# Performance work log

Measured on AMD Instinct MI355X. Metric: run time of the kernel, lower is better.

The kernel has to match this reference:

```python
"""Hybrid bidirectional encoder layer: parallel dilated sliding-window attention and differential attention branches merged by Griffin-style per-channel sigmoid gates, with Mamba-style SiLU gate paths, sandwich RMSNorm and adaLN conditioning.

Inputs:
  x          (BATCH, SEQ, D_MODEL) float32   residual stream
  c          (BATCH, D_MODEL) float32        per-sequence conditioning vector
  positions  (BATCH, SEQ) int32              rotary position ids
  per-layer parameters stacked on a leading DEPTH axis
Output:
  (BATCH, SEQ, D_MODEL) float32
"""
import math
import jax, jax.numpy as jnp
from jax import lax

D_MODEL = 1024
BATCH = 16
SEQ = 2048
DEPTH = 1

HEAD_DIM = 64
ROPE_THETA = 10000.0
EPS = 1e-6
NEG_INF = -1e30
DSW_WINDOWS = (128, 512, 2048)
DSW_DILATIONS = (1, 4, 16)
DSW_GROUPS = 3
DSW_HEADS_PER_GROUP = D_MODEL // 128
DSW_HEADS = DSW_GROUPS * DSW_HEADS_PER_GROUP
DSW_QKV_WIDTH = DSW_HEADS * HEAD_DIM
DSW_OUT_WIDTH = DSW_HEADS_PER_GROUP * HEAD_DIM
DIFF_HEADS = D_MODEL // (2 * HEAD_DIM)
DIFF_QK_WIDTH = DIFF_HEADS * 2 * HEAD_DIM
DIFF_V_WIDTH = DIFF_HEADS * 2 * HEAD_DIM
Q_BLOCK = 128
IN_WIDTHS = (DSW_QKV_WIDTH, DSW_QKV_WIDTH, DSW_QKV_WIDTH, DSW_OUT_WIDTH,
             DIFF_QK_WIDTH, DIFF_QK_WIDTH, DIFF_V_WIDTH, DIFF_V_WIDTH,
             2 * D_MODEL)
IN_WIDTH = sum(IN_WIDTHS)


def rms_norm(x, w):
    xf = x.astype(jnp.float32)
    y = xf * lax.rsqrt(jnp.mean(xf * xf, axis=-1, keepdims=True) + EPS)
    return (y * w.astype(jnp.float32)).astype(x.dtype)


def rope(x, positions):
    B, S = positions.shape
    half = x.shape[-1] // 2
    inv_freq = ROPE_THETA ** (-jnp.arange(half, dtype=jnp.float32) / half)
    ang = positions.astype(jnp.float32)[..., None] * inv_freq
    ang = ang.reshape((B, S) + (1,) * (x.ndim - 3) + (half,))
    cos, sin = jnp.cos(ang), jnp.sin(ang)
    xf = x.astype(jnp.float32)
    x1, x2 = xf[..., :half], xf[..., half:]
    out = jnp.concatenate([x1 * cos - x2 * sin, x2 * cos + x1 * sin], axis=-1)
    return out.astype(x.dtype)


def dilated_window_attention(q, k, v, window, dilation):
    """Bidirectional dilated sliding window: query at position p attends keys p + m*dilation,
    |m| <= window/(2*dilation). Keys are gathered by stride (residue classes mod dilation), then
    attended with banded blocks of the radius size.
    q,k,v: (B,S,H,Dh) -> out (B,S,H,Dh), log softmax denominator (B,S,H)."""
    B, S, H, Dh = q.shape
    r = window // (2 * dilation)
    L = S // dilation
    nb = -(-L // r)
    Lp = nb * r

    def to_blocks(t):
        t = t.reshape(B, L, dilation, H, Dh)
        t = jnp.pad(t, ((0, 0), (0, Lp - L), (0, 0), (0, 0), (0, 0)))
        return t.reshape(B, nb, r, dilation, H, Dh)

    def band(t):
        tp = jnp.pad(t, ((0, 0), (1, 1), (0, 0), (0, 0), (0, 0), (0, 0)))
        return jnp.concatenate([tp[:, :-2], tp[:, 1:-1], tp[:, 2:]], axis=2)

    qb = to_blocks(q)
    kw = band(to_blocks(k))
    vw = band(to_blocks(v))
    s = jnp.einsum('bnishe,bnjshe->bnshij', qb, kw).astype(jnp.float32) * (Dh ** -0.5)
    i = jnp.arange(r)[:, None]
    j = jnp.arange(3 * r)[None, :]
    lk = jnp.arange(nb)[:, None, None] * r + j[None] - r
    valid = (jnp.abs(j - r - i) <= r)[None] & (lk >= 0) & (lk < L)
    s = jnp.where(valid[None, :, None, None], s, NEG_INF)
    m = jnp.max(s, axis=-1, keepdims=True)
    p = jnp.exp(s - m)
    den = jnp.sum(p, axis=-1, keepdims=True)
    o = jnp.einsum('bnshij,bnjshe->bnishe', (p / den).astype(v.dtype), vw)
    lse = (m + jnp.log(den))[..., 0]
    o = o.reshape(B, Lp, dilation, H, Dh)[:, :L].reshape(B, S, H, Dh)
    lse = jnp.transpose(lse, (0, 1, 4, 2, 3)).reshape(B, Lp, dilation, H)[:, :L].reshape(B, S, H)
    return o, lse


def differential_attention(q, k, v, lam):
    """Dense bidirectional differential attention swept over 128-query blocks.
    q,k: (B,S,H,2,Dh); v: (B,S,H,2Dh); lam scalar -> (B,S,H,2Dh)."""
    B, S, H, _, Dh = q.shape
    nq = S // Q_BLOCK
    qblocks = jnp.moveaxis(q.reshape(B, nq, Q_BLOCK, H, 2, Dh), 1, 0)

    def one_block(qblk):
        s = jnp.einsum('bihce,bjhce->bhcij', qblk, k).astype(jnp.float32) * (Dh ** -0.5)
        p = jax.nn.softmax(s, axis=-1)
        a = p[:, :, 0] - lam * p[:, :, 1]
        return jnp.einsum('bhij,bjhe->bihe', a.astype(v.dtype), v)

    o = lax.map(one_block, qblocks)
    return jnp.moveaxis(o, 0, 1).reshape(B, S, H, 2 * Dh)


def hybrid_layer(x, c, positions, w_ada, b_ada, norm_pre, w_in, lambda_q1, lambda_k1,
                 lambda_q2, lambda_k2, diff_subln, w_proj_a, w_proj_b, w_out, norm_post,
                 lambda_init):
    B, S, D = x.shape
    mod = jax.nn.silu(c) @ w_ada + b_ada
    shift, scale, gate = jnp.split(mod, 3, axis=-1)
    h = rms_norm(x, norm_pre) * (1.0 + scale[:, None]) + shift[:, None]
    proj = h @ w_in
    points, acc = [], 0
    for wdt in IN_WIDTHS[:-1]:
        acc += wdt
        points.append(acc)
    qa, ka, va, za, qd, kd, vd, zd, gm = jnp.split(proj, points, axis=-1)

    qa = rope(qa.reshape(B, S, DSW_HEADS, HEAD_DIM), positions)
    ka = rope(ka.reshape(B, S, DSW_HEADS, HEAD_DIM), positions)
    va = va.reshape(B, S, DSW_HEADS, HEAD_DIM)
    outs, lses = [], []
    for g, (win, dil) in enumerate(zip(DSW_WINDOWS, DSW_DILATIONS)):
        sl = slice(g * DSW_HEADS_PER_GROUP, (g + 1) * DSW_HEADS_PER_GROUP)
        o_g, lse_g = dilated_window_attention(qa[:, :, sl], ka[:, :, sl], va[:, :, sl], win, dil)
        outs.append(o_g)
        lses.append(lse_g)
    alpha = jax.nn.softmax(jnp.stack(lses), axis=0)
    ya = jnp.sum(alpha[..., None] * jnp.stack(outs).astype(jnp.float32), axis=0)
    ya = ya.astype(x.dtype).reshape(B, S, DSW_OUT_WIDTH) * jax.nn.silu(za)
    pa = ya @ w_proj_a

    qd = rope(qd.reshape(B, S, DIFF_HEADS, 2, HEAD_DIM), positions)
    kd = rope(kd.reshape(B, S, DIFF_HEADS, 2, HEAD_DIM), positions)
    vd = vd.reshape(B, S, DIFF_HEADS, 2 * HEAD_DIM)
    f32 = jnp.float32
    lam = (jnp.exp(jnp.sum(lambda_q1.astype(f32) * lambda_k1.astype(f32)))
           - jnp.exp(jnp.sum(lambda_q2.astype(f32) * lambda_k2.astype(f32))) + lambda_init)
    yd = differential_attention(qd, kd, vd, lam)
    yd = rms_norm(yd, diff_subln) * (1.0 - lambda_init)
    yd = yd.reshape(B, S, DIFF_V_WIDTH) * jax.nn.silu(zd)
    pb = yd @ w_proj_b

    ga, gb = jnp.split(jax.nn.sigmoid(gm), 2, axis=-1)
    y = (ga * pa + gb * pb) @ w_out
    y = rms_norm(y, norm_post)
    return x + gate[:, None] * y


def setup_inputs(seed: int = 0) -> dict:
    key = jax.random.key(seed)
    ks = jax.random.split(key, 20)
    D = D_MODEL
    nrm = jax.random.normal
    x = nrm(ks[0], (BATCH, SEQ, D), jnp.float32)
    c = nrm(ks[1], (BATCH, D), jnp.float32)
    positions = (jnp.arange(SEQ, dtype=jnp.int32)[None, :]
                 + jax.random.randint(ks[2], (BATCH, 1), 0, 1024, dtype=jnp.int32))
    w_ada = nrm(ks[3], (DEPTH, D, 3 * D), jnp.float32) * (0.5 * D ** -0.5)
    b_ada = nrm(ks[4], (DEPTH, 3 * D), jnp.float32) * 0.02
    norm_pre = 1.0 + 0.01 * nrm(ks[5], (DEPTH, D), jnp.float32)
    w_in = nrm(ks[6], (DEPTH, D, IN_WIDTH), jnp.float32) * D ** -0.5
    lambda_q1 = nrm(ks[7], (DEPTH, HEAD_DIM), jnp.float32) * 0.1
    lambda_k1 = nrm(ks[8], (DEPTH, HEAD_DIM), jnp.float32) * 0.1
    lambda_q2 = nrm(ks[9], (DEPTH, HEAD_DIM), jnp.float32) * 0.1
    lambda_k2 = nrm(ks[10], (DEPTH, HEAD_DIM), jnp.float32) * 0.1
    diff_subln = 1.0 + 0.01 * nrm(ks[11], (DEPTH, 2 * HEAD_DIM), jnp.float32)
    w_proj_a = nrm(ks[12], (DEPTH, DSW_OUT_WIDTH, D), jnp.float32) * DSW_OUT_WIDTH ** -0.5
    w_proj_b = nrm(ks[13], (DEPTH, DIFF_V_WIDTH, D), jnp.float32) * DIFF_V_WIDTH ** -0.5
    w_out = nrm(ks[14], (DEPTH, D, D), jnp.float32) * D ** -0.5
    norm_post = 1.0 + 0.01 * nrm(ks[15], (DEPTH, D), jnp.float32)
    return {"x": x, "c": c, "positions": positions, "w_ada": w_ada, "b_ada": b_ada,
            "norm_pre": norm_pre, "w_in": w_in, "lambda_q1": lambda_q1, "lambda_k1": lambda_k1,
            "lambda_q2": lambda_q2, "lambda_k2": lambda_k2, "diff_subln": diff_subln,
            "w_proj_a": w_proj_a, "w_proj_b": w_proj_b, "w_out": w_out, "norm_post": norm_post}


def reference(x, c, positions, w_ada, b_ada, norm_pre, w_in, lambda_q1, lambda_k1,
              lambda_q2, lambda_k2, diff_subln, w_proj_a, w_proj_b, w_out, norm_post):
    for l in range(DEPTH):
        lambda_init = 0.8 - 0.6 * math.exp(-0.3 * l)
        x = hybrid_layer(x, c, positions, w_ada[l], b_ada[l], norm_pre[l], w_in[l],
                         lambda_q1[l], lambda_k1[l], lambda_q2[l], lambda_k2[l], diff_subln[l],
                         w_proj_a[l], w_proj_b[l], w_out[l], norm_post[l], lambda_init)
    return x
```

## Files before the change

### kernel.hip

```cpp
#include <hip/hip_runtime.h>
#include <hip/hip_cooperative_groups.h>
#include <cstdio>
#include <cstdint>
namespace cg = cooperative_groups;

constexpr int DM = 1024, NBATCH = 16, SEQ = 2048, MTOT = NBATCH * SEQ;
constexpr int NCHUNK = 2, MC = MTOT / NCHUNK, BPC = NBATCH / NCHUNK;
constexpr int NIN = 11264;
constexpr int C_QA = 0, C_KA = 1536, C_VA = 3072, C_ZA = 4608, C_QD = 5120, C_KD = 6144, C_VD = 7168, C_ZD = 8192, C_GA = 9216, C_GB = 10240;
constexpr int C_U = 0, C_Y = 1536;
constexpr int KCAT = 1536;
constexpr float QSCALE = 0.125f * 1.4426950408889634f;
constexpr float EPS = 1e-6f;
constexpr size_t MiB = 1u << 20;
constexpr size_t WS_MODP = 0;
constexpr size_t WS_LAM = 800 * 1024;
constexpr size_t WS_ROWSS = 832 * 1024;
constexpr size_t WS_BAR = 960 * 1024;
constexpr size_t WS_TAB = 1 * MiB;
constexpr size_t WS_WIN = 9 * MiB;
constexpr size_t WS_WCAT = 31 * MiB;
constexpr size_t WS_WOUT = 34 * MiB;
constexpr size_t WS_LSE = 36 * MiB;
constexpr size_t WS_H = 38 * MiB;
constexpr size_t WS_ACAT = 102 * MiB;
constexpr size_t WS_PROJ = 150 * MiB;
constexpr size_t WS_END = 502 * MiB;
constexpr int LDS_BYTES = 147456;
constexpr int NWAVES = 8;

#define LAS __attribute__((address_space(3)))
typedef unsigned short bf16_t;
typedef short bf16x8 __attribute__((ext_vector_type(8)));
typedef short s16x4 __attribute__((ext_vector_type(4)));
typedef float f32x4 __attribute__((ext_vector_type(4)));
typedef float f32x2 __attribute__((ext_vector_type(2)));
typedef float f32x16 __attribute__((ext_vector_type(16)));
typedef unsigned u32x4 __attribute__((ext_vector_type(4)));
typedef unsigned u32x2 __attribute__((ext_vector_type(2)));
typedef __bf16 bf16x2_t __attribute__((ext_vector_type(2)));
__device__ __forceinline__ unsigned cvtpk(float lo, float hi) { f32x2 v = {lo, hi}; bf16x2_t b = __builtin_convertvector(v, bf16x2_t); return __builtin_bit_cast(unsigned, b); }
// ... 116 lines not shown
            PG8_STAGE(PG8_SB(0, 1), b2 + hstepB, voffB);
            PG8_WAIT_V(6); PG8_BAR; PG8_MMA(1, 1, At, B1); PG8_BAR;
            PG8_LDB(B0, 1, 0); PG8_SCHED; PG8_LDA(At, 1, 0); PG8_STAGE(PG8_SA(0, 1), a2 + hstepA, voffA);
            PG8_WAIT_L(8); PG8_BAR; PG8_WAIT_L(0); PG8_MMA(0, 0, At, B0); PG8_BAR; PG8_SCHED;
            PG8_LDB(B1, 1, 1); PG8_STAGE(PG8_SB(1, 0), b3, voffB);
            PG8_BAR; PG8_WAIT_L(0); PG8_MMA(0, 1, At, B1); PG8_BAR;
            PG8_LDA(At, 1, 1); PG8_STAGE(PG8_SA(1, 0), a3, voffA);
            PG8_BAR; PG8_WAIT_L(0); PG8_MMA(1, 0, At, B0); PG8_BAR; PG8_SCHED;
            PG8_STAGE(PG8_SB(1, 1), b3 + hstepB, voffB);
            PG8_WAIT_V(6); PG8_BAR; PG8_MMA(1, 1, At, B1); PG8_BAR;
            }
        }
        if constexpr (NSEG == 2) { if (seg == 0) E.mid(acc, cur, wr, wc, fr, fq); }
        }
        if constexpr (ALIGN_EPI) { if (wr == 0) PG8_BAR; }
        if constexpr (!Epi::AFTER_DRAIN) { E(acc, cur, wr, wc, fr, fq); S.done(cur); }
        if (!has_next) break;
#pragma unroll
        for (int a = 0; a < 2; ++a)
#pragma unroll
            for (int b = 0; b < 2; ++b)
#pragma unroll
                for (int m = 0; m < 4; ++m)
#pragma unroll
                    for (int n = 0; n < 2; ++n) acc[a][b][m][n] = (f32x4){0.f, 0.f, 0.f, 0.f};
        cur = nxt; cA = nA; cB = nB; ++ui;
        if constexpr (ALIGN_EPI) { if (wr == 1) PG8_BAR; }
    }
    PG8_WAIT_V(0);
    if constexpr (!ALIGN_EPI) { if (wr == 0) PG8_BAR; }
    PG8_BAR;
// ... 1 lines not shown
#undef PG8_SA
#undef PG8_SB
#undef PG8_STAGE
#undef PG8_LDA
#undef PG8_LDB
#undef PG8_MMA
#undef PG8_WAIT_V
#undef PG8_WAIT_L
#undef PG8_BAR
#undef PG8_SCHED
}
}

namespace pg8 {
struct EpiIn {
    static constexpr bool PERM = true, AFTER_DRAIN = false; static constexpr int MID_T = 0;
    bf16_t* P; const float* tab;
    __device__ __forceinline__ void operator()(const f32x4 (&acc)[2][2][4][2], const Unit& u, int wr, int wc, int fr, int fq) const {
        const int pn = u.pn;
        int mode;
        if (pn < 6) mode = 1; else if (pn < 12) mode = 2; else if (pn < 18) mode = 0; else if (pn < 20) mode = 3; else if (pn < 24) mode = 1;
        else if (pn < 28) mode = 2; else if (pn < 32) mode = 0; else if (pn < 36) mode = 3; else mode = 4;
        int row0 = u.pm * BM + wr * 64 + fr, col0 = pn * BM + wc * 32 + 8 * fq;
        asm volatile("" : "+v"(row0), "+v"(col0));
#pragma unroll
        for (int ai = 0; ai < 2; ++ai)
#pragma unroll
            for (int m = 0; m < 4; ++m) {
                const int row = row0 + ai * HALF + m * 16;
                bf16_t* rowp = P + (size_t)row * NIN + col0;
#pragma unroll
                for (int bj = 0; bj < 2; ++bj) {
                    f32x4 v0 = acc[ai][bj][m][0], v1 = acc[ai][bj][m][1];
                    if (mode == 1 || mode == 2) {
                        const int f0 = ((col0 + bj * HALF) & 63) >> 1;
                        const float* tp = tab + ((size_t)row * 32 + f0) * 2;
                        const f32x4 c0 = *(const f32x4*)tp, c1 = *(const f32x4*)(tp + 4);
                        const float sc = (mode == 1) ? QSCALE : 1.0f;
                        f32x4 o0, o1;
                        o0[0] = (v0[0] * c0[0] - v0[1] * c0[1]) * sc; o0[1] = (v0[1] * c0[0] + v0[0] * c0[1]) * sc;
                        o0[2] = (v0[2] * c0[2] - v0[3] * c0[3]) * sc; o0[3] = (v0[3] * c0[2] + v0[2] * c0[3]) * sc;
                        o1[0] = (v1[0] * c1[0] - v1[1] * c1[1]) * sc; o1[1] = (v1[1] * c1[0] + v1[0] * c1[1]) * sc;
                        o1[2] = (v1[2] * c1[2] - v1[3] * c1[3]) * sc; o1[3] = (v1[3] * c1[2] + v1[2] * c1[3]) * sc;
                        v0 = o0; v1 = o1;
                    } else if (mode == 3) {
#pragma unroll
                        for (int e = 0; e < 4; ++e) { v0[e] = siluf_(v0[e]); v1[e] = siluf_(v1[e]); }
                    } else if (mode == 4) {
#pragma unroll
                        for (int e = 0; e < 4; ++e) { v0[e] = sigmoidf_(v0[e]); v1[e] = sigmoidf_(v1[e]); }
                    }
                    u32x4 w; w.x = cvtpk(v0[0], v0[1]); w.y = cvtpk(v0[2], v0[3]); w.z = cvtpk(v1[0], v1[1]); w.w = cvtpk(v1[2], v1[3]);
                    *(u32x4*)(rowp + bj * HALF) = w;
                }
            }
    }
};
struct EpiU {
    static constexpr bool PERM = true, AFTER_DRAIN = false; static constexpr int MID_T = 8;
    bf16_t* P;
    __device__ __forceinline__ void mid(f32x4 (&acc)[2][2][4][2], const Unit& u, int wr, int wc, int fr, int fq) const {
        int row0 = u.pm * BM + wr * 64 + fr, col0 = u.pn * BM + wc * 32 + 8 * fq;
        asm volatile("" : "+v"(row0), "+v"(col0));
#pragma unroll
        for (int ai = 0; ai < 2; ++ai)
#pragma unroll
            for (int m = 0; m < 4; ++m) {
                const bf16_t* rowp = P + (size_t)(row0 + ai * HALF + m * 16) * NIN + col0;
#pragma unroll
                for (int bj = 0; bj < 2; ++bj) {
                    const u32x4 a = *(const u32x4*)(rowp + C_GA + bj * HALF), b = *(const u32x4*)(rowp + C_GB + bj * HALF);
                    f32x4 r0, r1;
                    r0[0] = bflo(a.x) * frcp(bflo(b.x)); r0[1] = bfhi(a.x) * frcp(bfhi(b.x)); r0[2] = bflo(a.y) * frcp(bflo(b.y)); r0[3] = bfhi(a.y) * frcp(bfhi(b.y));
                    r1[0] = bflo(a.z) * frcp(bflo(b.z)); r1[1] = bfhi(a.z) * frcp(bfhi(b.z)); r1[2] = bflo(a.w) * frcp(bflo(b.w)); r1[3] = bfhi(a.w) * frcp(bfhi(b.w));
                    acc[ai][bj][m][0] *= r0; acc[ai][bj][m][1] *= r1;
                }
                if (m == 3) asm volatile("" ::: "memory");
            }
    }
    __device__ __forceinline__ void operator()(const f32x4 (&acc)[2][2][4][2], const Unit& u, int wr, int wc, int fr, int fq) const {
        int row0 = u.pm * BM + wr * 64 + fr, col0 = u.pn * BM + wc * 32 + 8 * fq;
        asm volatile("" : "+v"(row0), "+v"(col0));
#pragma unroll
        for (int ai = 0; ai < 2; ++ai)
#pragma unroll
            for (int m = 0; m < 4; ++m) {
                bf16_t* rowp = P + (size_t)(row0 + ai * HALF + m * 16) * NIN + col0;
#pragma unroll
                for (int bj = 0; bj < 2; ++bj) {
                    const u32x4 b = *(const u32x4*)(rowp + C_GB + bj * HALF);
                    const f32x4 v0 = acc[ai][bj][m][0], v1 = acc[ai][bj][m][1];
                    u32x4 w; w.x = cvtpk(v0[0] * bflo(b.x), v0[1] * bfhi(b.x)); w.y = cvtpk(v0[2] * bflo(b.y), v0[3] * bfhi(b.y));
                    w.z = cvtpk(v1[0] * bflo(b.z), v1[1] * bfhi(b.z)); w.w = cvtpk(v1[2] * bflo(b.w), v1[3] * bfhi(b.w));
                    *(u32x4*)(rowp + C_U + bj * HALF) = w;
                }
                if (m == 3) asm volatile("" ::: "memory");
            }
    }
};
struct EpiY {
    static constexpr bool PERM = true, AFTER_DRAIN = false; static constexpr int MID_T = 0;
    bf16_t* Y; float* rowss;
    __device__ __forceinline__ void operator()(const f32x4 (&acc)[2][2][4][2], const Unit& u, int wr, int wc, int fr, int fq) const {
        int row0 = u.pm * BM + wr * 64 + fr, col0 = u.pn * BM + wc * 32 + 8 * fq;
        asm volatile("" : "+v"(row0), "+v"(col0));
#pragma unroll
        for (int ai = 0; ai < 2; ++ai)
#pragma unroll
            for (int m = 0; m < 4; ++m) {
                const int row = row0 + ai * HALF + m * 16;
                bf16_t* rowp = Y + (size_t)row * KCAT + col0;
                float ss = 0.f;
#pragma unroll
                for (int bj = 0; bj < 2; ++bj) {
                    const f32x4 v0 = acc[ai][bj][m][0], v1 = acc[ai][bj][m][1];
                    ss += (v0[0] * v0[0] + v0[1] * v0[1]) + (v0[2] * v0[2] + v0[3] * v0[3]) + (v1[0] * v1[0] + v1[1] * v1[1]) + (v1[2] * v1[2] + v1[3] * v1[3]);
// ... 1 lines not shown
                    *(u32x4*)(rowp + bj * HALF) = w;
                }
                ss += __shfl_xor(ss, 16); ss += __shfl_xor(ss, 32);
                if (fq == 0) atomicAdd(rowss + row, ss);
            }
    }
};
}

__device__ __forceinline__ float wave_sum(float v) {
#pragma unroll
    for (int o = 1; o < 64; o <<= 1) v += __shfl_xor(v, o);
    return v;
}
__device__ __forceinline__ int win_dest_row(int n) {
    const bool rope = (n < C_VA) || (n >= C_QD && n < C_VD);
    if (!rope) return n;
    const int j = n & 63;
    return (n - j) + 2 * (j & 31) + (j >> 5);
}
template <bool PERMROWS>
__device__ __forceinline__ void transpose_item(const float* W, int N, bf16_t* WT, int ldk, int koff, LAS float* scr, int item, int lane) {
    const int nblk = N / 32, kb = item / nblk, nb = item % nblk, k0 = 64 * kb, n0 = 32 * nb;
#pragma unroll 8
    for (int i = 0; i < 32; ++i) { const int kk = 2 * i + (lane >> 5); scr[kk * 33 + (lane & 31)] = W[(size_t)(k0 + kk) * N + n0 + (lane & 31)]; }
    asm volatile("s_waitcnt lgkmcnt(0)" ::: "memory");
    const int c = lane & 7;
#pragma unroll
    for (int j = 0; j < 4; ++j) { const int n = (lane >> 3) + 8 * j; const LAS float* s = scr + (8 * c) * 33 + n;
        u32x4 o; o.x = cvtpk(s[0 * 33], s[1 * 33]); o.y = cvtpk(s[2 * 33], s[3 * 33]); o.z = cvtpk(s[4 * 33], s[5 * 33]); o.w = cvtpk(s[6 * 33], s[7 * 33]);
        const int dr = PERMROWS ? win_dest_row(n0 + n) : (n0 + n);
// ... 54 lines not shown
        __syncthreads();
    }
    {
        const int gt = vcu * 512 + tid, NGT = G * 512;
        float* rowss = (float*)(ws + WS_ROWSS);
        for (int e = gt; e < MTOT; e += NGT) rowss[e] = 0.f;
        if (vcu == 0 && wave == 0) {
            const float* q1 = (const float*)a.in[7]; const float* k1 = (const float*)a.in[8]; const float* q2 = (const float*)a.in[9]; const float* k2 = (const float*)a.in[10];
            const float s1 = wave_sum(q1[lane] * k1[lane]), s2 = wave_sum(q2[lane] * k2[lane]);
            if (lane == 0) *(float*)(ws + WS_LAM) = expf(s1) - expf(s2) + 0.2f;
        }
    }
}
__device__ __forceinline__ void p0b_weights(const Args& a, LAS unsigned char* lds, int vcu, int G) {
    int tid_ = threadIdx.x; asm volatile("" : "+v"(tid_)); const int tid = tid_, lane = tid & 63, wave = __builtin_amdgcn_readfirstlane(tid >> 6);
    const int* pos = (const int*)a.in[2];
    const float* w_in = (const float*)a.in[6];
    const float* w_pa = (const float*)a.in[12]; const float* w_pb = (const float*)a.in[13]; const float* w_out = (const float*)a.in[14];
    unsigned char* ws = a.ws;
    const int gw = vcu * NWAVES + wave, NGW = G * NWAVES;
    {
        LAS float* scr = (LAS float*)(lds + wave * 16384);
        constexpr int I_IN = (DM / 64) * (NIN / 32), I_A = (512 / 64) * (DM / 32), I_B = (DM / 64) * (DM / 32), I_O = I_B;
        bf16_t* WinT = (bf16_t*)(ws + WS_WIN); bf16_t* WcatT = (bf16_t*)(ws + WS_WCAT); bf16_t* WoutT = (bf16_t*)(ws + WS_WOUT);
        for (int it = gw; it < I_IN + I_A + I_B + I_O; it += NGW) {
            int r = it;
            if (r < I_IN) { transpose_item<true>(w_in, NIN, WinT, DM, 0, scr, r, lane); continue; } r -= I_IN;
            if (r < I_A) { transpose_item<false>(w_pa, DM, WcatT, KCAT, 0, scr, r, lane); continue; } r -= I_A;
            if (r < I_B) { transpose_item<false>(w_pb, DM, WcatT, KCAT, 512, scr, r, lane); continue; } r -= I_B;
            transpose_item<false>(w_out, DM, WoutT, DM, 0, scr, r, lane);
        }
    }
    {
        float* tab = (float*)(ws + WS_TAB);
        const int gt = vcu * 512 + tid, NGT = G * 512;
        for (int e = gt; e < MTOT * 32; e += NGT) {
            const int tok = e >> 5, f = e & 31;
            const float inv = exp2f(-(float)f * (13.287712379549449f / 32.0f));
            const float ang = (float)pos[tok] * inv;
            float s, cs; sincos_d((double)ang, s, cs);
            *(f32x2*)(tab + (size_t)e * 2) = (f32x2){cs, s};
        }
    }
}

__device__ __forceinline__ float mod_at(const float* modp, const float* b_ada, int b, int n) {
    float s = b_ada[n];
#pragma unroll
    for (int kq = 0; kq < 4; ++kq) s += modp[((size_t)kq * 16 + b) * 3072 + n];
    return s;
}
__device__ __forceinline__ void p1_h(const Args& a, int vcu, int G) {
    int tid_ = threadIdx.x; asm volatile("" : "+v"(tid_)); const int tid = tid_, lane = tid & 63, wave = __builtin_amdgcn_readfirstlane(tid >> 6);
    const float* x = (const float*)a.in[0]; const float* b_ada = (const float*)a.in[4]; const float* norm_pre = (const float*)a.in[5];
    const float* modp = (const float*)(a.ws + WS_MODP); bf16_t* H = (bf16_t*)(a.ws + WS_H);
    const int gw = vcu * NWAVES + wave, NGW = G * NWAVES;
    for (int grp = gw; grp < MTOT / 16; grp += NGW) {
        const int row0 = grp * 16, b = row0 / SEQ;
// ... 44 lines not shown
#define MFMA32(a, b, c) __builtin_amdgcn_mfma_f32_32x32x16_bf16((a), (b), (c), 0, 0, 0)
__device__ __forceinline__ int crow(int i, int hh) { return (i & 3) + 8 * (i >> 2) + 4 * hh; }
__device__ __forceinline__ bf16x8 pack8(const f32x16& x, int s) {
    u32x4 p; p.x = cvtpk(x[8 * s], x[8 * s + 1]); p.y = cvtpk(x[8 * s + 2], x[8 * s + 3]); p.z = cvtpk(x[8 * s + 4], x[8 * s + 5]); p.w = cvtpk(x[8 * s + 6], x[8 * s + 7]);
    return __builtin_bit_cast(bf16x8, p);
}
#define SBAR() __builtin_amdgcn_sched_barrier(0)
__device__ __forceinline__ float xmax32(float v) { auto rr = __builtin_amdgcn_permlane32_swap(__float_as_uint(v), __float_as_uint(v), false, false); return fmaxf(__uint_as_float(rr[0]), __uint_as_float(rr[1])); }
__device__ __forceinline__ float xsum32(float v) { auto rr = __builtin_amdgcn_permlane32_swap(__float_as_uint(v), __float_as_uint(v), false, false); return __uint_as_float(rr[0]) + __uint_as_float(rr[1]); }
__device__ __forceinline__ bf16x8 cat4(s16x4 lo, s16x4 hi) { return (bf16x8){lo[0], lo[1], lo[2], lo[3], hi[0], hi[1], hi[2], hi[3]}; }

__device__ __forceinline__ void dsw_task(LAS unsigned char* wl, bf16_t* P, float* lse, int bl, int g, int hd, int sres, int n, int lane) {
    const int r = lane & 31, hh = lane >> 5, dsh = 2 * g, L = SEQ >> dsh, hc = (g * 8 + hd) * 64, l0 = n * 32;
    const size_t rowbase = (size_t)bl * SEQ;
    const int tokq = ((l0 + r) << dsh) + sres;
    bf16_t* qrow = P + (rowbase + tokq) * NIN + C_QA + hc;
    bf16x8 qf[4];
#pragma unroll
    for (int s = 0; s < 4; ++s) qf[s] = *(const bf16x8*)(qrow + 16 * s + 8 * hh);
    u32x4 vreg[3][4];
#pragma unroll
    for (int kb = 0; kb < 3; ++kb)
#pragma unroll
        for (int pc = 0; pc < 4; ++pc) { int lk = l0 - 64 + 32 * kb + 16 * (pc & 1) + (lane >> 2); lk = lk < 0 ? 0 : (lk >= L ? L - 1 : lk);
            vreg[kb][pc] = *(const u32x4*)(P + (rowbase + ((lk << dsh) + sres)) * NIN + C_VA + hc + (pc >> 1) * 32 + (lane & 3) * 8); }
    f32x16 S[5];
#pragma unroll
    for (int kb = 0; kb < 5; ++kb) {
        int lk = l0 - 64 + 32 * kb + r; lk = lk < 0 ? 0 : (lk >= L ? L - 1 : lk);
        const bf16_t* krow = P + (rowbase + ((lk << dsh) + sres)) * NIN + C_KA + hc + 8 * hh;
        bf16x8 kf[4];
#pragma unroll
        for (int s = 0; s < 4; ++s) kf[s] = *(const bf16x8*)(krow + 16 * s);
        f32x16 acc = {};
#pragma unroll
        for (int s = 0; s < 4; ++s) acc = MFMA32(kf[s], qf[s], acc);
        S[kb] = acc;
    }
#pragma unroll
    for (int kb = 0; kb < 3; ++kb)
#pragma unroll
        for (int pc = 0; pc < 4; ++pc) *(LAS u32x4*)(wl + kb * 4096 + pc * 1024 + lane * 16) = vreg[kb][pc];
#pragma unroll
    for (int kb = 3; kb < 5; ++kb)
#pragma unroll
        for (int pc = 0; pc < 4; ++pc) { int lk = l0 - 64 + 32 * kb + 16 * (pc & 1) + (lane >> 2); lk = lk < 0 ? 0 : (lk >= L ? L - 1 : lk);
            vreg[kb - 3][pc] = *(const u32x4*)(P + (rowbase + ((lk << dsh) + sres)) * NIN + C_VA + hc + (pc >> 1) * 32 + (lane & 3) * 8); }
    const int lq = l0 + r;
    float mx = -1e30f;
#pragma unroll
    for (int kb = 0; kb < 5; ++kb)
#pragma unroll
        for (int i = 0; i < 16; ++i) { const int lk = l0 - 64 + 32 * kb + crow(i, hh); const int d = lk - lq;
            const bool valid = (lk >= 0) && (lk < L) && (d <= 64) && (d >= -64);
            const float v = valid ? S[kb][i] : -1e30f; S[kb][i] = v; mx = fmaxf(mx, v); }
    mx = fmaxf(mx, __shfl_xor(mx, 32));
    float sum = 0.f;
#pragma unroll
    for (int kb = 0; kb < 5; ++kb)
#pragma unroll
        for (int i = 0; i < 16; ++i) { const float p = fexp2(S[kb][i] - mx); S[kb][i] = p; sum += p; }
    sum += __shfl_xor(sum, 32);
// ... 34 lines not shown
    const int t0 = rq * 512;
#pragma unroll 1
    for (int g = 0; g < 3; ++g) {
        const int dil = 1 << (2 * g);
#pragma unroll 1
        for (int jj = 0; jj < 2; ++jj) { const int j = wave + 8 * jj; dsw_task(wl, P, lse, bl, g, hd, j % dil, (t0 / (32 * dil)) + j / dil, lane); }
    }
    __syncthreads();
    const size_t rowbase = (size_t)bl * SEQ + t0;
#pragma unroll 1
    for (int it = 0; it < 8; ++it) {
        const size_t row = rowbase + (tid >> 3) + 64 * it; const int piece = tid & 7;
        const float* lp = lse + row * 24 + hd;
        const float l0 = lp[0], l1 = lp[8], l2 = lp[16], mx = fmaxf(l0, fmaxf(l1, l2));
        float a0 = fexp2(l0 - mx), a1 = fexp2(l1 - mx), a2 = fexp2(l2 - mx); const float inv = 1.0f / (a0 + a1 + a2); a0 *= inv; a1 *= inv; a2 *= inv;
        const bf16_t* pr = P + row * NIN;
        const u32x4 o0 = *(const u32x4*)(pr + C_QA + hd * 64 + piece * 8), o1 = *(const u32x4*)(pr + C_QA + (8 + hd) * 64 + piece * 8), o2 = *(const u32x4*)(pr + C_QA + (16 + hd) * 64 + piece * 8);
        const u32x4 z = *(const u32x4*)(pr + C_ZA + hd * 64 + piece * 8);
        u32x4 w;
#define MRG(f) w.f = cvtpk((a0 * bflo(o0.f) + a1 * bflo(o1.f) + a2 * bflo(o2.f)) * bflo(z.f), (a0 * bfhi(o0.f) + a1 * bfhi(o1.f) + a2 * bfhi(o2.f)) * bfhi(z.f))
        MRG(x); MRG(y); MRG(z); MRG(w);
#undef MRG
        *(u32x4*)(Acat + row * KCAT + hd * 64 + piece * 8) = w;
    }
    __syncthreads();
}

constexpr float DIFF_THR = 6.0f;
__device__ __forceinline__ void diff_unit(LAS unsigned char* lds, const bf16_t* P, bf16_t* Acat, const float* subln, float lam, int bl, int h, int qb) {
    int tid_ = threadIdx.x; asm volatile("" : "+v"(tid_)); const int tid = tid_, lane = tid & 63, wave = __builtin_amdgcn_readfirstlane(tid >> 6);
    const int r = lane & 31, hh = lane >> 5, c = wave & 1, qi = wave >> 1;
    const size_t rowbase = (size_t)bl * SEQ;
    const size_t qrowi = rowbase + qb * 128 + qi * 32 + r;
    bf16x8 qf[4];
    { const bf16_t* qp = P + qrowi * NIN + C_QD + h * 128 + c * 64 + hh * 8;
#pragma unroll
      for (int s = 0; s < 4; ++s) qf[s] = *(const bf16x8*)(qp + 16 * s); }
    const bf16_t* ksrc[2]; const bf16_t* vsrc[2]; int kdst[2], vdst[2];
#pragma unroll
    for (int i = 0; i < 2; ++i) {
        const int p = tid + 512 * i, key = p >> 4, part = p & 15;
        ksrc[i] = P + (rowbase + key) * NIN + C_KD + h * 128 + part * 8; kdst[i] = (part >> 3) * 8320 + (part & 7) * 1040 + key * 16;
        vsrc[i] = P + (rowbase + key) * NIN + C_VD + h * 128 + part * 8; vdst[i] = 16640 + (part >> 2) * 4160 + (key >> 4) * 1024 + (key & 15) * 64 + (part & 3) * 16;
    }
    u32x4 kr[2], vr[2];
#pragma unroll
    for (int i = 0; i < 2; ++i) { kr[i] = *(const u32x4*)ksrc[i]; vr[i] = *(const u32x4*)vsrc[i]; }
#pragma unroll
    for (int i = 0; i < 2; ++i) { *(LAS u32x4*)(lds + kdst[i]) = kr[i]; *(LAS u32x4*)(lds + vdst[i]) = vr[i]; }
    __syncthreads();
    f32x16 O[4];
#pragma unroll
    for (int d = 0; d < 4; ++d) O[d] = (f32x16){};
    float m = -1e30f, l = 0.f;
    const int kfo = c * 8320 + hh * 1040 + r * 16;
    const int vfo = 16640 + ((lane >> 4) & 1) * 32 + (lane & 3) * 8 + (4 * hh + ((lane & 15) >> 2)) * 64;
    constexpr int NT = SEQ / 64;
#pragma unroll 1
    for (int t = 0; t < NT; ++t) {
        const int buf = (t & 1) * 33792;
        if (t + 1 < NT) {
#pragma unroll
            for (int i = 0; i < 2; ++i) { kr[i] = *(const u32x4*)(ksrc[i] + (size_t)(t + 1) * 64 * NIN); vr[i] = *(const u32x4*)(vsrc[i] + (size_t)(t + 1) * 64 * NIN); }
        }
        f32x16 S0 = {}, S1 = {};
        { const LAS unsigned char* kb = lds + buf + kfo;
          bf16x8 kf[8];
#pragma unroll
          for (int s = 0; s < 4; ++s) { kf[2 * s] = *(const LAS bf16x8*)(kb + s * 2080); kf[2 * s + 1] = *(const LAS bf16x8*)(kb + s * 2080 + 512); }
          SBAR();
#pragma unroll
          for (int s = 0; s < 4; ++s) { S0 = MFMA32(kf[2 * s], qf[s], S0); S1 = MFMA32(kf[2 * s + 1], qf[s], S1); } }
        const LAS unsigned char* vb = lds + buf + vfo;
        s16x4 vlo[2][4], vhi[2][4];
#pragma unroll
        for (int d = 0; d < 4; ++d) { vlo[0][d] = vtr(vb + d * 4160); vhi[0][d] = vtr(vb + d * 4160 + 512); }
        SBAR();
        float mx = fmaxf(S0[0], S1[0]);
// ... 37 lines not shown
        const float sc = lam / l;
#pragma unroll
        for (int d = 0; d < 4; ++d)
#pragma unroll
            for (int i = 0; i < 16; ++i) ex[(d * 16 + i) * 64] = O[d][i] * sc;
    }
    __syncthreads();
    if (c == 0) {
        const float inv = 1.0f / l; float ss = 0.f;
#pragma unroll
        for (int d = 0; d < 4; ++d)
#pragma unroll
            for (int i = 0; i < 16; ++i) { const float y = O[d][i] * inv - ex[(d * 16 + i) * 64]; O[d][i] = y; ss += y * y; }
        ss = xsum32(ss);
        const float rstd = 0.8f / sqrtf(ss * (1.0f / 128.0f) + EPS);
        const bf16_t* zrow = P + qrowi * NIN + C_ZD + h * 128; bf16_t* orow = Acat + qrowi * KCAT + 512 + h * 128;
#pragma unroll
        for (int d = 0; d < 4; ++d)
#pragma unroll
            for (int gq = 0; gq < 4; ++gq) { const int dim = 32 * d + 8 * gq + 4 * hh;
                const f32x4 w = *(const f32x4*)(subln + dim); const u32x2 z = *(const u32x2*)(zrow + dim);
                const u32x2 o = {cvtpk(O[d][4 * gq] * rstd * w[0] * bflo(z.x), O[d][4 * gq + 1] * rstd * w[1] * bfhi(z.x)), cvtpk(O[d][4 * gq + 2] * rstd * w[2] * bflo(z.y), O[d][4 * gq + 3] * rstd * w[3] * bfhi(z.y))};
                *(u32x2*)(orow + dim) = o; }
    }
    __syncthreads();
}
#define XB_TMO      128
#define XB_XCNT(j)  (256  + 64 * (j))
#define XB_XSUB(j)  (1280 + 64 * (j))
#define XB_XGEN(j)  (2304 + 64 * (j))
#define XB_TOP      3328
// ... 78 lines not shown
#define SEAM() do { for (int rs_ = 0; rs_ < REP_SYNC; ++rs_) xcd_barrier(xbar); } while (0)
    p0_prologue(args, lds, vcu, G);
    grid.sync();
    xbar = xcd_barrier_post(barw, (volatile LAS unsigned*)(lds + LDS_BYTES - 64));
    p1_h(args, vcu, G);
    p0b_weights(args, lds, vcu, G);
    SEAM();
    bf16_t* P = (bf16_t*)(ws + WS_PROJ); bf16_t* Acat = (bf16_t*)(ws + WS_ACAT); float* lse = (float*)(ws + WS_LSE);
#pragma unroll 1
    for (int ch = 0; ch < NCHUNK; ++ch) {
        if (ch > 0) p6_final(args, ch - 1, vcu, G);
        {
            typedef pg8::Gemm<MC, NIN, DM, DM, DM> GT; typedef pg8::StaticOrder<MC, NIN> SO;
            GT g{(const bf16_t*)(ws + WS_H) + (size_t)ch * MC * DM, (const bf16_t*)(ws + WS_WIN)};
            SO S; S.init(G, bx);
            pg8::EpiIn E{P, (const float*)(ws + WS_TAB) + (size_t)ch * MC * 64};
            pg8::gemm_phase<pg8::EpiIn, SO, GT, true, true>(lds, g, S, E);
        }
        SEAM();
        {
            for (int u = vcu; u < BPC * 8 * 4; u += G) dsw_unit(lds, P, lse, Acat, u >> 5, (u >> 2) & 7, u & 3);
            const float lam = *(const float*)(ws + WS_LAM); const float* subln = (const float*)args.in[11];
            for (int u = vcu; u < BPC * 8 * 16; u += G) diff_unit(lds, P, Acat, subln, lam, u >> 7, (u >> 4) & 7, u & 15);
        }
        SEAM();
        {
            typedef pg8::Gemm<MC, DM, KCAT, KCAT, KCAT> GT; typedef pg8::StaticOrder<MC, DM> SO;
            GT g{Acat, (const bf16_t*)(ws + WS_WCAT)};
            SO S; S.init(G, bx);
            pg8::EpiU E{P};
            pg8::gemm_phase<pg8::EpiU, SO, GT, true, true>(lds, g, S, E);
        }
        SEAM();
        {
            typedef pg8::Gemm<MC, DM, DM, NIN, DM> GT; typedef pg8::StaticOrder<MC, DM> SO;
            GT g{P + C_U, (const bf16_t*)(ws + WS_WOUT)};
            SO S; S.init(G, bx);
            pg8::EpiY E{Acat, (float*)(ws + WS_ROWSS) + (size_t)ch * MC};
            pg8::gemm_phase<pg8::EpiY, SO, GT, true, true>(lds, g, S, E);
        }
        SEAM();
    }
    p6_final(args, NCHUNK - 1, vcu, G);
#undef SEAM
}

extern "C" void kernel_launch(void* const* d_in, const int* in_sizes, int n_in, void* d_out, int out_size, void* d_ws, size_t ws_size, hipStream_t stream) {
    static int grid = 0;
    if (grid == 0) {
        if (n_in != 16 || out_size != MTOT * DM || ws_size < WS_END) { fprintf(stderr, "kernel_launch: unexpected shapes: n_in %d out %d ws %zu (need %zu)\n", n_in, out_size, ws_size, (size_t)WS_END); grid = -1; return; }
// ... 19 lines not shown
```

Measured before the change: 2.005 ms.

## Write diff-attention K/V head-major and compute RoPE angles inline in GEMM epilogue

```diff
diff --git a/kernel.hip b/kernel.hip
--- a/kernel.hip
+++ b/kernel.hip
@@ -7,7 +7,8 @@
 constexpr int DM = 1024, NBATCH = 16, SEQ = 2048, MTOT = NBATCH * SEQ;
 constexpr int NCHUNK = 2, MC = MTOT / NCHUNK, BPC = NBATCH / NCHUNK;
 constexpr int NIN = 11264;
-constexpr int C_QA = 0, C_KA = 1536, C_VA = 3072, C_ZA = 4608, C_QD = 5120, C_KD = 6144, C_VD = 7168, C_ZD = 8192, C_GA = 9216, C_GB = 10240;
+constexpr int NP = 9216;
+constexpr int C_QA = 0, C_KA = 1536, C_VA = 3072, C_ZA = 4608, C_QD = 5120, C_ZD = 6144, C_GA = 7168, C_GB = 8192;
 constexpr int C_U = 0, C_Y = 1536;
 constexpr int KCAT = 1536;
 constexpr float QSCALE = 0.125f * 1.4426950408889634f;
@@ -25,6 +26,7 @@
 constexpr size_t WS_H = 38 * MiB;
 constexpr size_t WS_ACAT = 102 * MiB;
 constexpr size_t WS_PROJ = 150 * MiB;
+constexpr size_t WS_KVD = 438 * MiB;
 constexpr size_t WS_END = 502 * MiB;
 constexpr int LDS_BYTES = 147456;
 constexpr int NWAVES = 8;
@@ -171,7 +173,11 @@
         if constexpr (NSEG == 2) { if (seg == 0) E.mid(acc, cur, wr, wc, fr, fq); }
         }
         if constexpr (ALIGN_EPI) { if (wr == 0) PG8_BAR; }
-        if constexpr (!Epi::AFTER_DRAIN) { E(acc, cur, wr, wc, fr, fq); S.done(cur); }
+        if constexpr (!Epi::AFTER_DRAIN) { E(acc, cur, wr, wc, fr, fq);
+#ifdef REP_EPI
+            if constexpr (Epi::REP2) { asm volatile("" ::: "memory"); E(acc, cur, wr, wc, fr, fq); }
+#endif
+            S.done(cur); }
         if (!has_next) break;
 #pragma unroll
         for (int a = 0; a < 2; ++a)
@@ -203,8 +209,8 @@
 
 namespace pg8 {
 struct EpiIn {
-    static constexpr bool PERM = true, AFTER_DRAIN = false; static constexpr int MID_T = 0;
-    bf16_t* P; const float* tab;
+    static constexpr bool PERM = true, AFTER_DRAIN = false, REP2 = true; static constexpr int MID_T = 0;
+    bf16_t* P; bf16_t* KVD; const int* pos;
     __device__ __forceinline__ void operator()(const f32x4 (&acc)[2][2][4][2], const Unit& u, int wr, int wc, int fr, int fq) const {
         const int pn = u.pn;
         int mode;
@@ -212,25 +218,36 @@
         else if (pn < 28) mode = 2; else if (pn < 32) mode = 0; else if (pn < 36) mode = 3; else mode = 4;
         int row0 = u.pm * BM + wr * 64 + fr, col0 = pn * BM + wc * 32 + 8 * fq;
         asm volatile("" : "+v"(row0), "+v"(col0));
+        float posf[8], ifr[2][4]; const float sc = (mode == 1) ? QSCALE : 1.0f;
+        if (mode == 1 || mode == 2) {
+#pragma unroll
+            for (int i = 0; i < 8; ++i) posf[i] = (float)pos[row0 + (i >> 2) * HALF + (i & 3) * 16];
+#pragma unroll
+            for (int bj = 0; bj < 2; ++bj)
+#pragma unroll
+                for (int e2 = 0; e2 < 4; ++e2) { const int f = (((col0 + bj * HALF) & 63) >> 1) + e2; ifr[bj][e2] = fexp2(-(float)f * (13.287712379549449f / 32.0f)) * 0.15915494309189535f; }
+        }
 #pragma unroll
         for (int ai = 0; ai < 2; ++ai)
 #pragma unroll
             for (int m = 0; m < 4; ++m) {
                 const int row = row0 + ai * HALF + m * 16;
-                bf16_t* rowp = P + (size_t)row * NIN + col0;
+                bf16_t* rowp; size_t bjstep;
+                if (pn >= 24 && pn < 32) { const int isv = pn >= 28, hp = pn - (isv ? 28 : 24);
+                    rowp = KVD + ((size_t)((row >> 11) * 8 + hp * 2) * SEQ + (row & (SEQ - 1))) * 256 + isv * 128 + wc * 32 + 8 * fq; bjstep = (size_t)SEQ * 256; }
+                else { rowp = P + (size_t)row * NP + (col0 - (pn >= 32 ? 2048 : 0)); bjstep = HALF; }
 #pragma unroll
                 for (int bj = 0; bj < 2; ++bj) {
                     f32x4 v0 = acc[ai][bj][m][0], v1 = acc[ai][bj][m][1];
                     if (mode == 1 || mode == 2) {
-                        const int f0 = ((col0 + bj * HALF) & 63) >> 1;
-                        const float* tp = tab + ((size_t)row * 32 + f0) * 2;
-                        const f32x4 c0 = *(const f32x4*)tp, c1 = *(const f32x4*)(tp + 4);
-                        const float sc = (mode == 1) ? QSCALE : 1.0f;
+                        float cs[4], sn[4];
+#pragma unroll
+                        for (int e2 = 0; e2 < 4; ++e2) { const float rev = __builtin_amdgcn_fractf(posf[ai * 4 + m] * ifr[bj][e2]); cs[e2] = __builtin_amdgcn_cosf(rev) * sc; sn[e2] = __builtin_amdgcn_sinf(rev) * sc; }
                         f32x4 o0, o1;
-                        o0[0] = (v0[0] * c0[0] - v0[1] * c0[1]) * sc; o0[1] = (v0[1] * c0[0] + v0[0] * c0[1]) * sc;
-                        o0[2] = (v0[2] * c0[2] - v0[3] * c0[3]) * sc; o0[3] = (v0[3] * c0[2] + v0[2] * c0[3]) * sc;
-                        o1[0] = (v1[0] * c1[0] - v1[1] * c1[1]) * sc; o1[1] = (v1[1] * c1[0] + v1[0] * c1[1]) * sc;
-                        o1[2] = (v1[2] * c1[2] - v1[3] * c1[3]) * sc; o1[3] = (v1[3] * c1[2] + v1[2] * c1[3]) * sc;
+                        o0[0] = v0[0] * cs[0] - v0[1] * sn[0]; o0[1] = v0[1] * cs[0] + v0[0] * sn[0];
+                        o0[2] = v0[2] * cs[1] - v0[3] * sn[1]; o0[3] = v0[3] * cs[1] + v0[2] * sn[1];
+                        o1[0] = v1[0] * cs[2] - v1[1] * sn[2]; o1[1] = v1[1] * cs[2] + v1[0] * sn[2];
+                        o1[2] = v1[2] * cs[3] - v1[3] * sn[3]; o1[3] = v1[3] * cs[3] + v1[2] * sn[3];
                         v0 = o0; v1 = o1;
                     } else if (mode == 3) {
 #pragma unroll
@@ -240,13 +257,13 @@
                         for (int e = 0; e < 4; ++e) { v0[e] = sigmoidf_(v0[e]); v1[e] = sigmoidf_(v1[e]); }
                     }
                     u32x4 w; w.x = cvtpk(v0[0], v0[1]); w.y = cvtpk(v0[2], v0[3]); w.z = cvtpk(v1[0], v1[1]); w.w = cvtpk(v1[2], v1[3]);
-                    *(u32x4*)(rowp + bj * HALF) = w;
+                    *(u32x4*)(rowp + bj * bjstep) = w;
                 }
             }
     }
 };
 struct EpiU {
-    static constexpr bool PERM = true, AFTER_DRAIN = false; static constexpr int MID_T = 8;
+    static constexpr bool PERM = true, AFTER_DRAIN = false, REP2 = false; static constexpr int MID_T = 8;
     bf16_t* P;
     __device__ __forceinline__ void mid(f32x4 (&acc)[2][2][4][2], const Unit& u, int wr, int wc, int fr, int fq) const {
         int row0 = u.pm * BM + wr * 64 + fr, col0 = u.pn * BM + wc * 32 + 8 * fq;
@@ -255,7 +272,7 @@
         for (int ai = 0; ai < 2; ++ai)
 #pragma unroll
             for (int m = 0; m < 4; ++m) {
-                const bf16_t* rowp = P + (size_t)(row0 + ai * HALF + m * 16) * NIN + col0;
+                const bf16_t* rowp = P + (size_t)(row0 + ai * HALF + m * 16) * NP + col0;
 #pragma unroll
                 for (int bj = 0; bj < 2; ++bj) {
                     const u32x4 a = *(const u32x4*)(rowp + C_GA + bj * HALF), b = *(const u32x4*)(rowp + C_GB + bj * HALF);
@@ -274,7 +291,7 @@
         for (int ai = 0; ai < 2; ++ai)
 #pragma unroll
             for (int m = 0; m < 4; ++m) {
-                bf16_t* rowp = P + (size_t)(row0 + ai * HALF + m * 16) * NIN + col0;
+                bf16_t* rowp = P + (size_t)(row0 + ai * HALF + m * 16) * NP + col0;
 #pragma unroll
                 for (int bj = 0; bj < 2; ++bj) {
                     const u32x4 b = *(const u32x4*)(rowp + C_GB + bj * HALF);
@@ -288,7 +305,7 @@
     }
 };
 struct EpiY {
-    static constexpr bool PERM = true, AFTER_DRAIN = false; static constexpr int MID_T = 0;
+    static constexpr bool PERM = true, AFTER_DRAIN = false, REP2 = false; static constexpr int MID_T = 0;
     bf16_t* Y; float* rowss;
     __device__ __forceinline__ void operator()(const f32x4 (&acc)[2][2][4][2], const Unit& u, int wr, int wc, int fr, int fq) const {
         int row0 = u.pm * BM + wr * 64 + fr, col0 = u.pn * BM + wc * 32 + 8 * fq;
@@ -320,7 +337,7 @@
     return v;
 }
 __device__ __forceinline__ int win_dest_row(int n) {
-    const bool rope = (n < C_VA) || (n >= C_QD && n < C_VD);
+    const bool rope = (n < 3072) || (n >= 5120 && n < 7168);
     if (!rope) return n;
     const int j = n & 63;
     return (n - j) + 2 * (j & 31) + (j >> 5);
@@ -405,7 +422,6 @@
 }
 __device__ __forceinline__ void p0b_weights(const Args& a, LAS unsigned char* lds, int vcu, int G) {
     int tid_ = threadIdx.x; asm volatile("" : "+v"(tid_)); const int tid = tid_, lane = tid & 63, wave = __builtin_amdgcn_readfirstlane(tid >> 6);
-    const int* pos = (const int*)a.in[2];
     const float* w_in = (const float*)a.in[6];
     const float* w_pa = (const float*)a.in[12]; const float* w_pb = (const float*)a.in[13]; const float* w_out = (const float*)a.in[14];
     unsigned char* ws = a.ws;
@@ -422,17 +438,6 @@
             transpose_item<false>(w_out, DM, WoutT, DM, 0, scr, r, lane);
         }
     }
-    {
-        float* tab = (float*)(ws + WS_TAB);
-        const int gt = vcu * 512 + tid, NGT = G * 512;
-        for (int e = gt; e < MTOT * 32; e += NGT) {
-            const int tok = e >> 5, f = e & 31;
-            const float inv = exp2f(-(float)f * (13.287712379549449f / 32.0f));
-            const float ang = (float)pos[tok] * inv;
-            float s, cs; sincos_d((double)ang, s, cs);
-            *(f32x2*)(tab + (size_t)e * 2) = (f32x2){cs, s};
-        }
-    }
 }
 
 __device__ __forceinline__ float mod_at(const float* modp, const float* b_ada, int b, int n) {
@@ -507,7 +512,7 @@
     const int r = lane & 31, hh = lane >> 5, dsh = 2 * g, L = SEQ >> dsh, hc = (g * 8 + hd) * 64, l0 = n * 32;
     const size_t rowbase = (size_t)bl * SEQ;
     const int tokq = ((l0 + r) << dsh) + sres;
-    bf16_t* qrow = P + (rowbase + tokq) * NIN + C_QA + hc;
+    bf16_t* qrow = P + (rowbase + tokq) * NP + C_QA + hc;
     bf16x8 qf[4];
 #pragma unroll
     for (int s = 0; s < 4; ++s) qf[s] = *(const bf16x8*)(qrow + 16 * s + 8 * hh);
@@ -516,12 +521,12 @@
     for (int kb = 0; kb < 3; ++kb)
 #pragma unroll
         for (int pc = 0; pc < 4; ++pc) { int lk = l0 - 64 + 32 * kb + 16 * (pc & 1) + (lane >> 2); lk = lk < 0 ? 0 : (lk >= L ? L - 1 : lk);
-            vreg[kb][pc] = *(const u32x4*)(P + (rowbase + ((lk << dsh) + sres)) * NIN + C_VA + hc + (pc >> 1) * 32 + (lane & 3) * 8); }
+            vreg[kb][pc] = *(const u32x4*)(P + (rowbase + ((lk << dsh) + sres)) * NP + C_VA + hc + (pc >> 1) * 32 + (lane & 3) * 8); }
     f32x16 S[5];
 #pragma unroll
     for (int kb = 0; kb < 5; ++kb) {
         int lk = l0 - 64 + 32 * kb + r; lk = lk < 0 ? 0 : (lk >= L ? L - 1 : lk);
-        const bf16_t* krow = P + (rowbase + ((lk << dsh) + sres)) * NIN + C_KA + hc + 8 * hh;
+        const bf16_t* krow = P + (rowbase + ((lk << dsh) + sres)) * NP + C_KA + hc + 8 * hh;
         bf16x8 kf[4];
 #pragma unroll
         for (int s = 0; s < 4; ++s) kf[s] = *(const bf16x8*)(krow + 16 * s);
@@ -538,7 +543,7 @@
     for (int kb = 3; kb < 5; ++kb)
 #pragma unroll
         for (int pc = 0; pc < 4; ++pc) { int lk = l0 - 64 + 32 * kb + 16 * (pc & 1) + (lane >> 2); lk = lk < 0 ? 0 : (lk >= L ? L - 1 : lk);
-            vreg[kb - 3][pc] = *(const u32x4*)(P + (rowbase + ((lk << dsh) + sres)) * NIN + C_VA + hc + (pc >> 1) * 32 + (lane & 3) * 8); }
+            vreg[kb - 3][pc] = *(const u32x4*)(P + (rowbase + ((lk << dsh) + sres)) * NP + C_VA + hc + (pc >> 1) * 32 + (lane & 3) * 8); }
     const int lq = l0 + r;
     float mx = -1e30f;
 #pragma unroll
@@ -603,7 +608,7 @@
         const float* lp = lse + row * 24 + hd;
         const float l0 = lp[0], l1 = lp[8], l2 = lp[16], mx = fmaxf(l0, fmaxf(l1, l2));
         float a0 = fexp2(l0 - mx), a1 = fexp2(l1 - mx), a2 = fexp2(l2 - mx); const float inv = 1.0f / (a0 + a1 + a2); a0 *= inv; a1 *= inv; a2 *= inv;
-        const bf16_t* pr = P + row * NIN;
+        const bf16_t* pr = P + row * NP;
         const u32x4 o0 = *(const u32x4*)(pr + C_QA + hd * 64 + piece * 8), o1 = *(const u32x4*)(pr + C_QA + (8 + hd) * 64 + piece * 8), o2 = *(const u32x4*)(pr + C_QA + (16 + hd) * 64 + piece * 8);
         const u32x4 z = *(const u32x4*)(pr + C_ZA + hd * 64 + piece * 8);
         u32x4 w;
@@ -616,21 +621,21 @@
 }
 
 constexpr float DIFF_THR = 6.0f;
-__device__ __forceinline__ void diff_unit(LAS unsigned char* lds, const bf16_t* P, bf16_t* Acat, const float* subln, float lam, int bl, int h, int qb) {
+__device__ __forceinline__ void diff_unit(LAS unsigned char* lds, const bf16_t* P, const bf16_t* KVD, bf16_t* Acat, const float* subln, float lam, int bl, int h, int qb) {
     int tid_ = threadIdx.x; asm volatile("" : "+v"(tid_)); const int tid = tid_, lane = tid & 63, wave = __builtin_amdgcn_readfirstlane(tid >> 6);
     const int r = lane & 31, hh = lane >> 5, c = wave & 1, qi = wave >> 1;
     const size_t rowbase = (size_t)bl * SEQ;
     const size_t qrowi = rowbase + qb * 128 + qi * 32 + r;
     bf16x8 qf[4];
-    { const bf16_t* qp = P + qrowi * NIN + C_QD + h * 128 + c * 64 + hh * 8;
+    { const bf16_t* qp = P + qrowi * NP + C_QD + h * 128 + c * 64 + hh * 8;
 #pragma unroll
       for (int s = 0; s < 4; ++s) qf[s] = *(const bf16x8*)(qp + 16 * s); }
     const bf16_t* ksrc[2]; const bf16_t* vsrc[2]; int kdst[2], vdst[2];
 #pragma unroll
     for (int i = 0; i < 2; ++i) {
         const int p = tid + 512 * i, key = p >> 4, part = p & 15;
-        ksrc[i] = P + (rowbase + key) * NIN + C_KD + h * 128 + part * 8; kdst[i] = (part >> 3) * 8320 + (part & 7) * 1040 + key * 16;
-        vsrc[i] = P + (rowbase + key) * NIN + C_VD + h * 128 + part * 8; vdst[i] = 16640 + (part >> 2) * 4160 + (key >> 4) * 1024 + (key & 15) * 64 + (part & 3) * 16;
+        ksrc[i] = KVD + ((size_t)(bl * 8 + h) * SEQ + key) * 256 + part * 8; kdst[i] = (part >> 3) * 8320 + (part & 7) * 1040 + key * 16;
+        vsrc[i] = KVD + ((size_t)(bl * 8 + h) * SEQ + key) * 256 + 128 + part * 8; vdst[i] = 16640 + (part >> 2) * 4160 + (key >> 4) * 1024 + (key & 15) * 64 + (part & 3) * 16;
     }
     u32x4 kr[2], vr[2];
 #pragma unroll
@@ -650,7 +655,7 @@
         const int buf = (t & 1) * 33792;
         if (t + 1 < NT) {
 #pragma unroll
-            for (int i = 0; i < 2; ++i) { kr[i] = *(const u32x4*)(ksrc[i] + (size_t)(t + 1) * 64 * NIN); vr[i] = *(const u32x4*)(vsrc[i] + (size_t)(t + 1) * 64 * NIN); }
+            for (int i = 0; i < 2; ++i) { kr[i] = *(const u32x4*)(ksrc[i] + (size_t)(t + 1) * 64 * 256); vr[i] = *(const u32x4*)(vsrc[i] + (size_t)(t + 1) * 64 * 256); }
         }
         f32x16 S0 = {}, S1 = {};
         { const LAS unsigned char* kb = lds + buf + kfo;
@@ -718,7 +723,7 @@
             for (int i = 0; i < 16; ++i) { const float y = O[d][i] * inv - ex[(d * 16 + i) * 64]; O[d][i] = y; ss += y * y; }
         ss = xsum32(ss);
         const float rstd = 0.8f / sqrtf(ss * (1.0f / 128.0f) + EPS);
-        const bf16_t* zrow = P + qrowi * NIN + C_ZD + h * 128; bf16_t* orow = Acat + qrowi * KCAT + 512 + h * 128;
+        const bf16_t* zrow = P + qrowi * NP + C_ZD + h * 128; bf16_t* orow = Acat + qrowi * KCAT + 512 + h * 128;
 #pragma unroll
         for (int d = 0; d < 4; ++d)
 #pragma unroll
@@ -827,14 +832,14 @@
             typedef pg8::Gemm<MC, NIN, DM, DM, DM> GT; typedef pg8::StaticOrder<MC, NIN> SO;
             GT g{(const bf16_t*)(ws + WS_H) + (size_t)ch * MC * DM, (const bf16_t*)(ws + WS_WIN)};
             SO S; S.init(G, bx);
-            pg8::EpiIn E{P, (const float*)(ws + WS_TAB) + (size_t)ch * MC * 64};
+            pg8::EpiIn E{P, (bf16_t*)(ws + WS_KVD), (const int*)args.in[2] + (size_t)ch * MC};
             pg8::gemm_phase<pg8::EpiIn, SO, GT, true, true>(lds, g, S, E);
         }
         SEAM();
         {
             for (int u = vcu; u < BPC * 8 * 4; u += G) dsw_unit(lds, P, lse, Acat, u >> 5, (u >> 2) & 7, u & 3);
             const float lam = *(const float*)(ws + WS_LAM); const float* subln = (const float*)args.in[11];
-            for (int u = vcu; u < BPC * 8 * 16; u += G) diff_unit(lds, P, Acat, subln, lam, u >> 7, (u >> 4) & 7, u & 15);
+            for (int u = vcu; u < BPC * 8 * 16; u += G) diff_unit(lds, P, (const bf16_t*)(ws + WS_KVD), Acat, subln, lam, u >> 7, (u >> 4) & 7, u & 15);
         }
         SEAM();
         {
@@ -846,7 +851,7 @@
         }
         SEAM();
         {
-            typedef pg8::Gemm<MC, DM, DM, NIN, DM> GT; typedef pg8::StaticOrder<MC, DM> SO;
+            typedef pg8::Gemm<MC, DM, DM, NP, DM> GT; typedef pg8::StaticOrder<MC, DM> SO;
             GT g{P + C_U, (const bf16_t*)(ws + WS_WOUT)};
             SO S; S.init(G, bx);
             pg8::EpiY E{Acat, (float*)(ws + WS_ROWSS) + (size_t)ch * MC};
```

After: 1.949 ms. 2.8% less time.
